# Kernel optimization log

Hardware: AMD Instinct MI355X
Metric: run time of the kernel (lower is better)

The kernel has to match this reference:

```python
"""Hybrid bidirectional encoder trunk (DEPTH layers) applied to two request batches with shared weights.

Each layer: pre-RMSNorm -> ONE combined input projection whose columns are partitioned into
[q | k | v | ssm-input | attention-gate | ssm-gate]. Branch A is a bidirectional S5-style MIMO
complex-diagonal state-space layer (32 groups of 16 channels, 64-dim complex state per group,
ZOH discretisation, associative scan forward and backward, sum of the two directions, + D*u, then
GELU and a GLU that projects to D_MODEL). Branch B is bidirectional grouped-query attention (16 q /
4 kv heads, head_dim 64) with per-head RMS-normalised q/k and 2-D axial rotary positions over the
token grid (row = t // GRID_W, col = t % GRID_W), swept in 128-query blocks, then projected to
D_MODEL. Branches are merged by per-channel sigmoid gates computed from the normalised input, then
one output projection adds to the residual. Then pre-RMSNorm squared-ReLU MLP (4*D_MODEL).

Inputs:  x_prompt (BATCH, SEQ, D_MODEL), x_sample (DEC_BATCH, DEC_SEQ, D_MODEL), weights stacked
         with a leading DEPTH axis.
Outputs: (y_prompt (BATCH, SEQ, D_MODEL), y_sample (DEC_BATCH, DEC_SEQ, D_MODEL)).
"""
import math
import jax, jax.numpy as jnp
from jax import lax

D_MODEL = 1024
BATCH = 16
SEQ = 4096
DEPTH = 2
DEC_BATCH = 2
DEC_SEQ = 8192

GRID_W = 64
N_Q_HEADS = 16
N_KV_HEADS = 4
HEAD_DIM = 64
Q_BLOCK = 128
ROPE_THETA = 10000.0
AXIS_DIM = HEAD_DIM // 2
Q_WIDTH = N_Q_HEADS * HEAD_DIM
KV_WIDTH = N_KV_HEADS * HEAD_DIM
SSM_WIDTH = 512
SSM_GROUP = 16
N_SSM_GROUPS = SSM_WIDTH // SSM_GROUP
SSM_STATE = 64
N_DIRECTIONS = 2
STEP_MIN = 1e-3
STEP_MAX = 1e-1
D_FF = 4 * D_MODEL
EPS = 1e-6
IN_WIDTH = Q_WIDTH + 2 * KV_WIDTH + SSM_WIDTH + 2 * D_MODEL
SPLIT_POINTS = (
    Q_WIDTH,
    Q_WIDTH + KV_WIDTH,
    Q_WIDTH + 2 * KV_WIDTH,
    Q_WIDTH + 2 * KV_WIDTH + SSM_WIDTH,
    Q_WIDTH + 2 * KV_WIDTH + SSM_WIDTH + D_MODEL,
)


def rms_norm(x, gain):
    xf = x.astype(jnp.float32)
    xf = xf * lax.rsqrt(jnp.mean(xf * xf, axis=-1, keepdims=True) + EPS)
    return (xf * gain.astype(jnp.float32)).astype(x.dtype)


def axial_rope_tables(seq_len):
    """cos/sin of shape (L, HEAD_DIM//2): first AXIS_DIM//2 pairs use the row index,
    the remaining pairs use the column index."""
    rows = seq_len // GRID_W
    row_idx = jnp.broadcast_to(jnp.arange(rows)[:, None], (rows, GRID_W)).reshape(seq_len)
    col_idx = jnp.broadcast_to(jnp.arange(GRID_W)[None, :], (rows, GRID_W)).reshape(seq_len)
    inv_freq = ROPE_THETA ** (-jnp.arange(0, AXIS_DIM, 2, dtype=jnp.float32) / AXIS_DIM)
    ang_r = row_idx.astype(jnp.float32)[:, None] * inv_freq[None, :]
    ang_c = col_idx.astype(jnp.float32)[:, None] * inv_freq[None, :]
    ang = jnp.concatenate([ang_r, ang_c], axis=-1)
    return jnp.cos(ang), jnp.sin(ang)


def apply_axial_rope(x, cos, sin):
    xf = x.astype(jnp.float32).reshape(*x.shape[:-1], HEAD_DIM // 2, 2)
    x1, x2 = xf[..., 0], xf[..., 1]
    c = cos[:, None, :]
    s = sin[:, None, :]
    out = jnp.stack([x1 * c - x2 * s, x1 * s + x2 * c], axis=-1).reshape(x.shape)
    return out.astype(x.dtype)


def gqa_attention(q, k, v):
    """Bidirectional GQA swept over 128-query blocks.
    q (B, L, Hq, Dh), k/v (B, L, Hkv, Dh) -> (B, L, Hq*Dh)."""
    b, l = q.shape[0], q.shape[1]
    rep = N_Q_HEADS // N_KV_HEADS
    n_blocks = l // Q_BLOCK
    qb = q.reshape(b, n_blocks, Q_BLOCK, N_KV_HEADS, rep, HEAD_DIM).transpose(1, 0, 2, 3, 4, 5)
    scale = HEAD_DIM ** -0.5

    def block(q_blk):
        s = jnp.einsum("bqgrd,bkgd->bgrqk", q_blk, k,
                       preferred_element_type=jnp.float32) * scale
        p = jax.nn.softmax(s, axis=-1)
        return jnp.einsum("bgrqk,bkgd->bqgrd", p.astype(v.dtype), v)

    o = lax.map(block, qb)
    return o.transpose(1, 0, 2, 3, 4, 5).reshape(b, l, Q_WIDTH)


def _linear_recurrence(e1, e2):
    a1, x1 = e1
    a2, x2 = e2
    return a1 * a2, a2 * x1 + x2


def s5_bidirectional(u, lam_re, lam_im, log_step, b_re, b_im, c_re, c_im, d_skip):
    """u (B, L, SSM_WIDTH); direction-stacked params: lam (2, G, P), log_step (2, G),
    b (2, G, P, 16), c (2, G, 16, P); d_skip (SSM_WIDTH,). Returns (B, L, SSM_WIDTH)."""
    bsz, l, _ = u.shape
    uf = u.astype(jnp.float32).reshape(bsz, l, N_SSM_GROUPS, SSM_GROUP)
    lam = lax.complex(lam_re.astype(jnp.float32), lam_im.astype(jnp.float32))
    step = jnp.exp(log_step.astype(jnp.float32))
    lam_bar = jnp.exp(lam * step[..., None])
    b = lax.complex(b_re.astype(jnp.float32), b_im.astype(jnp.float32))
    b_bar = ((lam_bar - 1.0) / lam)[..., None] * b
    c = lax.complex(c_re.astype(jnp.float32), c_im.astype(jnp.float32))

    def one_sequence(useq):
        ucx = useq.astype(jnp.complex64)
        outs = []
        for direction, rev in ((0, False), (1, True)):
            bu = jnp.einsum("gpc,lgc->lgp", b_bar[direction], ucx)
            a = jnp.broadcast_to(lam_bar[direction], bu.shape)
            _, h = lax.associative_scan(_linear_recurrence, (a, bu), reverse=rev, axis=0)
            outs.append(jnp.einsum("gcp,lgp->lgc", c[direction], h).real)
        return outs[0] + outs[1]

    y = lax.map(one_sequence, uf)
    y = y + d_skip.astype(jnp.float32).reshape(N_SSM_GROUPS, SSM_GROUP) * uf
    return y.reshape(bsz, l, SSM_WIDTH).astype(u.dtype)


def encoder_layer(x, cos, sin, norm_mix, w_in, q_norm, k_norm, w_attn_proj,
                  lam_re, lam_im, log_step, b_re, b_im, c_re, c_im, d_skip,
                  w_glu_a, w_glu_b, w_out, norm_mlp, w_ff1, w_ff2):
    bsz, l, _ = x.shape
    xn = rms_norm(x, norm_mix)
    proj = xn @ w_in
    q, k, v, u, g_attn, g_ssm = jnp.split(proj, SPLIT_POINTS, axis=-1)

    q = rms_norm(q.reshape(bsz, l, N_Q_HEADS, HEAD_DIM), q_norm)
    k = rms_norm(k.reshape(bsz, l, N_KV_HEADS, HEAD_DIM), k_norm)
    q = apply_axial_rope(q, cos, sin)
    k = apply_axial_rope(k, cos, sin)
    v = v.reshape(bsz, l, N_KV_HEADS, HEAD_DIM)
    attn_out = gqa_attention(q, k, v) @ w_attn_proj

    y = jax.nn.gelu(s5_bidirectional(u, lam_re, lam_im, log_step, b_re, b_im, c_re, c_im, d_skip))
    ssm_out = (y @ w_glu_a) * jax.nn.sigmoid(y @ w_glu_b)

    merged = jax.nn.sigmoid(g_attn) * attn_out + jax.nn.sigmoid(g_ssm) * ssm_out
    x = x + merged @ w_out

    h = rms_norm(x, norm_mlp)
    x = x + jnp.square(jax.nn.relu(h @ w_ff1)) @ w_ff2
    return x


def setup_inputs(seed: int = 0) -> dict:
    key = jax.random.key(seed)
    ks = jax.random.split(key, 24)
    f32 = jnp.float32

    def normal(k, shape, scale):
        return jax.random.normal(k, shape, f32) * scale

    n_idx = jnp.arange(SSM_STATE, dtype=f32)
    lam_shape = (DEPTH, N_DIRECTIONS, N_SSM_GROUPS, SSM_STATE)
    return {
        "x_prompt": jax.random.normal(ks[0], (BATCH, SEQ, D_MODEL), f32),
        "x_sample": jax.random.normal(ks[1], (DEC_BATCH, DEC_SEQ, D_MODEL), f32),
        "norm_mix": 1.0 + normal(ks[2], (DEPTH, D_MODEL), 0.02),
        "w_in": normal(ks[3], (DEPTH, D_MODEL, IN_WIDTH), D_MODEL ** -0.5),
        "q_norm": 1.0 + normal(ks[4], (DEPTH, HEAD_DIM), 0.02),
        "k_norm": 1.0 + normal(ks[5], (DEPTH, HEAD_DIM), 0.02),
        "w_attn_proj": normal(ks[6], (DEPTH, Q_WIDTH, D_MODEL), Q_WIDTH ** -0.5),
        "ssm_lambda_re": -0.5 + normal(ks[7], lam_shape, 0.01),
        "ssm_lambda_im": math.pi * n_idx + normal(ks[8], lam_shape, 0.01),
        "ssm_log_step": jax.random.uniform(ks[9], (DEPTH, N_DIRECTIONS, N_SSM_GROUPS), f32,
                                           math.log(STEP_MIN), math.log(STEP_MAX)),
        "ssm_b_re": normal(ks[10], (DEPTH, N_DIRECTIONS, N_SSM_GROUPS, SSM_STATE, SSM_GROUP), SSM_GROUP ** -0.5),
        "ssm_b_im": normal(ks[11], (DEPTH, N_DIRECTIONS, N_SSM_GROUPS, SSM_STATE, SSM_GROUP), SSM_GROUP ** -0.5),
        "ssm_c_re": normal(ks[12], (DEPTH, N_DIRECTIONS, N_SSM_GROUPS, SSM_GROUP, SSM_STATE), SSM_STATE ** -0.5),
        "ssm_c_im": normal(ks[13], (DEPTH, N_DIRECTIONS, N_SSM_GROUPS, SSM_GROUP, SSM_STATE), SSM_STATE ** -0.5),
        "ssm_d": normal(ks[14], (DEPTH, SSM_WIDTH), 1.0),
        "w_glu_a": normal(ks[15], (DEPTH, SSM_WIDTH, D_MODEL), SSM_WIDTH ** -0.5),
        "w_glu_b": normal(ks[16], (DEPTH, SSM_WIDTH, D_MODEL), SSM_WIDTH ** -0.5),
        "w_out": normal(ks[17], (DEPTH, D_MODEL, D_MODEL), D_MODEL ** -0.5),
        "norm_mlp": 1.0 + normal(ks[18], (DEPTH, D_MODEL), 0.02),
        "w_ff1": normal(ks[19], (DEPTH, D_MODEL, D_FF), D_MODEL ** -0.5),
        "w_ff2": normal(ks[20], (DEPTH, D_FF, D_MODEL), D_FF ** -0.5),
    }


def reference(x_prompt, x_sample, norm_mix, w_in, q_norm, k_norm, w_attn_proj,
              ssm_lambda_re, ssm_lambda_im, ssm_log_step, ssm_b_re, ssm_b_im,
              ssm_c_re, ssm_c_im, ssm_d, w_glu_a, w_glu_b, w_out, norm_mlp, w_ff1, w_ff2):
    def trunk(x):
        cos, sin = axial_rope_tables(x.shape[1])
        for i in range(DEPTH):
            x = encoder_layer(
                x, cos, sin, norm_mix[i], w_in[i], q_norm[i], k_norm[i], w_attn_proj[i],
                ssm_lambda_re[i], ssm_lambda_im[i], ssm_log_step[i], ssm_b_re[i], ssm_b_im[i],
                ssm_c_re[i], ssm_c_im[i], ssm_d[i], w_glu_a[i], w_glu_b[i], w_out[i],
                norm_mlp[i], w_ff1[i], w_ff2[i])
        return x

    y_prompt = trunk(x_prompt)
    y_sample = trunk(x_sample)
    return (y_prompt, y_sample)
```

## Files before the change

### kernel.hip

```cpp
#include <hip/hip_runtime.h>
#include <hip/hip_cooperative_groups.h>
#include <cstdio>
namespace cg = cooperative_groups;

typedef unsigned short u16;
typedef __attribute__((ext_vector_type(8))) short bf16x8;
typedef __attribute__((ext_vector_type(4))) float f32x4;
typedef __attribute__((ext_vector_type(16))) float f32x16;
typedef __attribute__((ext_vector_type(4))) unsigned u32x4;
typedef __attribute__((ext_vector_type(2))) unsigned u32x2;
typedef __attribute__((ext_vector_type(2))) float f32x2;
typedef __attribute__((ext_vector_type(2))) __bf16 bf16v2;

#define DI __device__ __forceinline__
#ifndef PROBE_MASK
#define PROBE_MASK 0
#endif
#ifndef STAGGER_SLEEP
#define STAGGER_SLEEP 0
#endif
#ifndef N_LAUNCH_MODE
#define N_LAUNCH_MODE 1
#endif

// ... 99 lines not shown
DI void stage_rc(int b, int& R, int& C) {
  int st = b / 1024, sb = b % 1024, swz = sb ^ (((sb >> 9) & 1) << 5);
  R = (st >> 1) * 16 + swz / 64; C = (st & 1) * 32 + (swz % 64) / 2;
}

typedef f32x4 AccT[2][2][4][2];

template <class Epi>
DI void gemm_tile(const u16* __restrict__ A, const u16* __restrict__ Bt, const int lda, const int ldb, const int gsB, const int tmB, const int K, Epi&& epi) {
  const int TID = opaque_tid();
  extern __shared__ __attribute__((aligned(16))) unsigned char smem[];
  u16* shm = (u16*)smem;
#define SA(b, h) (shm + ((b) * 2 + (h)) * GHT)
#define SB(b, h) (shm + (4 + (b) * 2 + (h)) * GHT)
  int R0, C0, R1, C1;
  stage_rc(TID * 16, R0, C0);
  stage_rc(TID * 16 + 8192, R1, C1);
  const unsigned voA0 = (unsigned)(R0 * lda + C0) * 2u, voA1 = (unsigned)(R1 * lda + C1) * 2u;
  const unsigned voB0 = (unsigned)(R0 * ldb + (C0 & 15) + (C0 >> 4) * gsB) * 2u, voB1 = (unsigned)(R1 * ldb + (C1 & 15) + (C1 >> 4) * gsB) * 2u;
  const int hA = GHALF * lda, hB = GHALF * ldb;
  const unsigned wid_u = __builtin_amdgcn_readfirstlane(TID >> 6);
#define STAGE_A(PTR, half, kt) do { const char* _g = sgpr_ptr((const char*)(A + (size_t)(half) * hA + (size_t)(kt) * GBK)); \
    char* _l = (char*)(PTR) + wid_u * 1024u; \
    GLDS(_g + voA0, _l); GLDS(_g + voA1, _l + 8192); } while (0)
#define STAGE_B(PTR, half, kt) do { const char* _g = sgpr_ptr((const char*)(Bt + (size_t)(half) * hB + (tmB ? (size_t)((((kt) >> 2) << 16) + (((kt) & 3) << 6)) : (size_t)(kt) * (size_t)(4 * gsB)))); \
    char* _l = (char*)(PTR) + wid_u * 1024u; \
    GLDS(_g + voB0, _l); GLDS(_g + voB1, _l + 8192); } while (0)
#define LDA(dst, b, h) for (int m = 0; m < 4; ++m) for (int k = 0; k < 2; ++k) \
    dst[m][k] = *reinterpret_cast<const bf16x8*>((char*)SA(b, h) + lds_byte(wr * 64 + m * 16 + fr, k * 32 + fq * 8))
#define LDB(dst, b, h) for (int n = 0; n < 2; ++n) for (int k = 0; k < 2; ++k) \
    dst[n][k] = *reinterpret_cast<const bf16x8*>((char*)SB(b, h) + lds_byte(wc * 32 + n * 16 + fr, k * 32 + fq * 8))
#define MMA(ai, bj, At, Bq) do { __builtin_amdgcn_s_setprio(1); \
    for (int m = 0; m < 4; ++m) for (int n = 0; n < 2; ++n) for (int k = 0; k < 2; ++k) \
      acc[ai][bj][m][n] = __builtin_amdgcn_mfma_f32_16x16x32_bf16(At[m][k], Bq[n][k], acc[ai][bj][m][n], 0, 0, 0); \
    __builtin_amdgcn_s_setprio(0); } while (0)

  const int wid = TID >> 6, lane = TID & 63, wr = wid >> 2, wc = wid & 3, fr = lane & 15, fq = lane >> 4;
  AccT acc;
#pragma unroll
  for (int a = 0; a < 2; ++a)
#pragma unroll
    for (int b = 0; b < 2; ++b)
#pragma unroll
      for (int m = 0; m < 4; ++m)
#pragma unroll
        for (int n = 0; n < 2; ++n) acc[a][b][m][n] = f32x4{0.f, 0.f, 0.f, 0.f};
  bf16x8 At[4][2], B0[2][2], B1[2][2];
  const int nt = K / GBK;
  STAGE_B(SB(0, 0), 0, 0); STAGE_A(SA(0, 0), 0, 0);
  STAGE_B(SB(0, 1), 1, 0); STAGE_A(SA(0, 1), 1, 0);
  if (wr == 1) BAR;
  WAIT_V(4); BAR;
  STAGE_B(SB(1, 0), 0, 1); STAGE_A(SA(1, 0), 0, 1); STAGE_B(SB(1, 1), 1, 1);
  WAIT_V(6); BAR;
  for (int t = 0; t < nt - 2; t += 2) {
    LDB(B0, 0, 0); SCHED; LDA(At, 0, 0); STAGE_A(SA(1, 1), 1, t + 1);
    WAIT_L(8); BAR; WAIT_L(0); MMA(0, 0, At, B0); BAR; SCHED;
    LDB(B1, 0, 1); STAGE_B(SB(0, 0), 0, t + 2);
    BAR; WAIT_L(0); MMA(0, 1, At, B1); BAR;
    LDA(At, 0, 1); STAGE_A(SA(0, 0), 0, t + 2);
    BAR; WAIT_L(0); MMA(1, 0, At, B0); BAR; SCHED;
    STAGE_B(SB(0, 1), 1, t + 2);
    WAIT_V(6); BAR; MMA(1, 1, At, B1); BAR;
    LDB(B0, 1, 0); SCHED; LDA(At, 1, 0); STAGE_A(SA(0, 1), 1, t + 2);
    WAIT_L(8); BAR; WAIT_L(0); MMA(0, 0, At, B0); BAR; SCHED;
    LDB(B1, 1, 1); STAGE_B(SB(1, 0), 0, t + 3);
    BAR; WAIT_L(0); MMA(0, 1, At, B1); BAR;
    LDA(At, 1, 1); STAGE_A(SA(1, 0), 0, t + 3);
    BAR; WAIT_L(0); MMA(1, 0, At, B0); BAR; SCHED;
    STAGE_B(SB(1, 1), 1, t + 3);
    WAIT_V(6); BAR; MMA(1, 1, At, B1); BAR;
  }
  { LDB(B0, 0, 0); LDA(At, 0, 0); STAGE_A(SA(1, 1), 1, nt - 1);
    BAR; WAIT_L(0); MMA(0, 0, At, B0); BAR;
    LDB(B1, 0, 1); BAR; WAIT_L(0); MMA(0, 1, At, B1); BAR;
    LDA(At, 0, 1); WAIT_V(4); BAR; WAIT_L(0); MMA(1, 0, At, B0); MMA(1, 1, At, B1); BAR; }
  { LDB(B0, 1, 0); LDA(At, 1, 0); WAIT_V(2); BAR; WAIT_L(0); MMA(0, 0, At, B0); BAR;
    LDB(B1, 1, 1); WAIT_V(0); BAR; WAIT_L(0); MMA(0, 1, At, B1); BAR;
    LDA(At, 1, 1); BAR; WAIT_L(0); MMA(1, 0, At, B0); MMA(1, 1, At, B1); BAR; }
  if (wr == 0) BAR;
  epi(acc);
#undef SA
#undef SB
}

template <class F>
DI void epi_for(AccT& acc, F&& f) {
  const int TID = opaque_tid();
  const int _wid = TID >> 6, _lane = TID & 63, _wr = _wid >> 2, _wc = _wid & 3, _fr = _lane & 15, _fq = _lane >> 4;
#pragma unroll
  for (int _ai = 0; _ai < 2; ++_ai)
#pragma unroll
    for (int _bj = 0; _bj < 2; ++_bj)
#pragma unroll
      for (int _m = 0; _m < 4; ++_m)
#pragma unroll
        for (int _n = 0; _n < 2; ++_n)
          f(_ai * 128 + _wr * 64 + _m * 16 + _fq * 4, _bj * 128 + _wc * 32 + _n * 16 + _fr, acc[_ai][_bj][_m][_n]);
}

DI void tile_map(int w, int ntn, int& tm, int& tn) {
  int xcd = w & 7, r = w >> 3;
  tn = r % ntn; tm = (r / ntn) * 8 + xcd;
}

DI void transpose_tile(const float* __restrict__ src, int N, u16* __restrict__ dst, int K, int tk, int tn, const float* __restrict__ gain) {
  const int TID = opaque_tid();
  extern __shared__ __attribute__((aligned(16))) unsigned char smem[];
  float* tile = (float*)smem;
  const int t = TID;
  {
    int rk = t >> 3, cs = (t & 7) * 8;
    const float4* s = (const float4*)(src + (size_t)(tk * 64 + rk) * N + tn * 64 + cs);
    float4 a = s[0], b = s[1];
    if (gain) { const float gk = gain[tk * 64 + rk]; a.x *= gk; a.y *= gk; a.z *= gk; a.w *= gk; b.x *= gk; b.y *= gk; b.z *= gk; b.w *= gk; }
    float* d = tile + rk * 65 + cs;
    d[0] = a.x; d[1] = a.y; d[2] = a.z; d[3] = a.w; d[4] = b.x; d[5] = b.y; d[6] = b.z; d[7] = b.w;
  }
  __syncthreads();
  {
    int n = t >> 3, ks = (t & 7) * 8;
    u32x4 o;
    o[0] = pk2(tile[(ks + 0) * 65 + n], tile[(ks + 1) * 65 + n]);
    o[1] = pk2(tile[(ks + 2) * 65 + n], tile[(ks + 3) * 65 + n]);
    o[2] = pk2(tile[(ks + 4) * 65 + n], tile[(ks + 5) * 65 + n]);
    o[3] = pk2(tile[(ks + 6) * 65 + n], tile[(ks + 7) * 65 + n]);
    *(u32x4*)(dst + (size_t)(tn * 64 + n) * K + tk * 64 + ks) = o;
  }
  __syncthreads();
}

DI void phase_prep_a(const P& p) {
  const int TID = opaque_tid();
  const int bid = blockIdx.x, nb = gridDim.x;
  for (int w = bid; w < 7680; w += nb) {
    int layer = w / 3840, r = w % 3840;
    const float* src; u16* dst; int K, N, tl; const float* gain = nullptr;
    if (r < 1024) { src = p.in[3] + (size_t)layer * 1024 * 4096; dst = (u16*)(p.ws + WS_WT_IN) + (size_t)layer * 4096 * 1024; K = 1024; N = 4096; tl = r; gain = p.in[2] + layer * 1024; }
    else if (r < 1280) { src = p.in[6] + (size_t)layer * 1024 * 1024; dst = (u16*)(p.ws + WS_WT_AP) + (size_t)layer * 1024 * 1024; K = 1024; N = 1024; tl = r - 1024; }
    else if (r < 1408) { src = p.in[15] + (size_t)layer * 512 * 1024; dst = (u16*)(p.ws + WS_WT_GA) + (size_t)layer * 1024 * 512; K = 512; N = 1024; tl = r - 1280; }
    else if (r < 1536) { src = p.in[16] + (size_t)layer * 512 * 1024; dst = (u16*)(p.ws + WS_WT_GB) + (size_t)layer * 1024 * 512; K = 512; N = 1024; tl = r - 1408; }
    else if (r < 1792) { src = p.in[17] + (size_t)layer * 1024 * 1024; dst = (u16*)(p.ws + WS_WT_OUT) + (size_t)layer * 1024 * 1024; K = 1024; N = 1024; tl = r - 1536; }
    else if (r < 2816) { src = p.in[19] + (size_t)layer * 1024 * 4096; dst = (u16*)(p.ws + WS_WT_FF1) + (size_t)layer * 4096 * 1024; K = 1024; N = 4096; tl = r - 1792; gain = p.in[18] + layer * 1024; }
    else { src = p.in[20] + (size_t)layer * 4096 * 1024; dst = (u16*)(p.ws + WS_WT_FF2) + (size_t)layer * 1024 * 4096; K = 4096; N = 1024; tl = r - 2816; }
    int ntn = N / 64;
    transpose_tile(src, N, dst, K, tl / ntn, tl % ntn, gain);
  }
  const int gtid = bid * 512 + TID, nth = nb * 512;
  float2* LP = (float2*)(p.ws + WS_LPOW);
  float2* BB = (float2*)(p.ws + WS_BBAR);
  for (int i = gtid; i < 8192; i += nth) {
    int lg = i >> 6;
    double step = exp((double)p.in[9][lg]);
    double lr = p.in[7][i], li = p.in[8][i];
    double zr = lr * step, zi = li * step;
    for (int tau = 0; tau <= 32; ++tau) {
      double e = exp(zr * tau), sn, cs;
      sincos_d(zi * tau, &sn, &cs);
      LP[(size_t)i * 33 + tau] = make_float2((float)(e * cs), (float)(e * sn));
    }
    double e = exp(zr), sn, cs;
    sincos_d(zi, &sn, &cs);
    double nr = e * cs - 1.0, ni = e * sn, den = lr * lr + li * li;
    double fr = (nr * lr + ni * li) / den, fi = (ni * lr - nr * li) / den;
    for (int ci = 0; ci < 16; ++ci) {
      double br = p.in[10][(size_t)i * 16 + ci], bi = p.in[11][(size_t)i * 16 + ci];
      BB[(size_t)i * 16 + ci] = make_float2((float)(fr * br - fi * bi), (float)(fr * bi + fi * br));
    }
  }
  float2* RP = (float2*)(p.ws + WS_ROPE);
  for (int i = gtid; i < 128 * 16; i += nth) {
    int pos = i >> 4, f = i & 15;
    double inv = exp(-(double)(2 * f) / 32.0 * 9.210340371976184);
    double sn, cs;
    sincos_d((double)pos * inv, &sn, &cs);
    RP[i] = make_float2((float)cs, (float)sn);
  }
}

DI void phase_prep_b(const P& p) {
  const int TID = opaque_tid();
  const int gtid = blockIdx.x * 512 + TID, nth = gridDim.x * 512;
  const float2* LP = (const float2*)(p.ws + WS_LPOW);
  const float2* BB = (const float2*)(p.ws + WS_BBAR);
  float* KT = (float*)(p.ws + WS_KTAB);
  const float* cre = p.in[12];
  const float* cim = p.in[13];
  for (int i = gtid; i < (1 << 20); i += nth) {
    int ci = i & 15, co = (i >> 4) & 15, tau = (i >> 8) & 31, lg = i >> 13;
    float s = 0.f;
    for (int pp = 0; pp < 64; ++pp) {
      float cr = cre[(size_t)(lg * 16 + co) * 64 + pp], cI = cim[(size_t)(lg * 16 + co) * 64 + pp];
      float2 l = LP[(size_t)(lg * 64 + pp) * 33 + tau];
      float2 b = BB[(size_t)(lg * 64 + pp) * 16 + ci];
      float xr = l.x * b.x - l.y * b.y, xi = l.x * b.y + l.y * b.x;
      s += cr * xr - cI * xi;
    }
    KT[i] = s;
  }
  u16* W1 = (u16*)(p.ws + WS_W1T);
  for (int i = gtid; i < (1 << 23); i += nth) {
    int k = i & 511, n = (i >> 9) & 255, g = (i >> 17) & 31, layer = i >> 22;
    int dir = n >> 7, pp = (n >> 1) & 63, ri = n & 1, s = k >> 4, ci = k & 15;
    int e = dir ? s : 31 - s;
    int lg = (layer * 2 + dir) * 32 + g;
    float2 l = LP[(size_t)(lg * 64 + pp) * 33 + e];
    float2 b = BB[(size_t)(lg * 64 + pp) * 16 + ci];
    float v = ri ? (l.x * b.y + l.y * b.x) : (l.x * b.x - l.y * b.y);
    W1[i] = f2bf(v);
  }
  u16* WY = (u16*)(p.ws + WS_WYT);
  for (int i = gtid; i < (1 << 23); i += nth) {
    int kk = i & 255, n = (i >> 8) & 511, g = (i >> 17) & 31, layer = i >> 22;
    int t = n >> 4, co = n & 15, dir = kk >> 7, pp = (kk >> 1) & 63, ri = kk & 1;
    int e = dir ? 32 - t : t + 1;
    int lg = (layer * 2 + dir) * 32 + g;
    float cr = cre[(size_t)(lg * 16 + co) * 64 + pp], cI = cim[(size_t)(lg * 16 + co) * 64 + pp];
    float2 l = LP[(size_t)(lg * 64 + pp) * 33 + e];
    float v = ri ? -(cr * l.y + cI * l.x) : (cr * l.x - cI * l.y);
    WY[((size_t)((layer * 32 + g) * 512 + n)) * ASTR + 512 + kk] = f2bf(v);
  }
}

DI void phase_prep_c(const P& p) {
  const int TID = opaque_tid();
#if PROBE_MASK & 64
  {
    u32x4* dst = (u32x4*)(p.ws + WS_FF);
    u32x4 z; z[0] = 1; z[1] = 2; z[2] = 3; z[3] = 4;
    for (unsigned i = blockIdx.x * 512 + TID; i < 640u * 65536u; i += gridDim.x * 512) { z[0] = i * 2654435761u; z[1] = z[0] ^ (i << 7); z[2] = z[1] * 40503u + i; z[3] = z[2] ^ z[0]; dst[i] = z; }
  }
#endif
  const int gtid = blockIdx.x * 512 + TID, nth = gridDim.x * 512;
  const float* KT = (const float*)(p.ws + WS_KTAB);
  u16* WY = (u16*)(p.ws + WS_WYT);
  for (int i = gtid; i < (1 << 21); i += nth) {
    int k8 = i & 63, n = (i >> 6) & 511, g = (i >> 15) & 31, layer = i >> 20;
    int t = n >> 4, co = n & 15, s = k8 >> 1, ci0 = (k8 & 1) * 8;
    int tau = t - s;
    float v[8];
    if (tau > 0) {
      const float* q = KT + ((((size_t)(layer * 2 + 0) * 32 + g) * 32 + tau) * 16 + co) * 16 + ci0;
#pragma unroll
      for (int j = 0; j < 8; ++j) v[j] = q[j];
    } else if (tau < 0) {
      const float* q = KT + ((((size_t)(layer * 2 + 1) * 32 + g) * 32 - tau) * 16 + co) * 16 + ci0;
#pragma unroll
      for (int j = 0; j < 8; ++j) v[j] = q[j];
    } else {
      const float* q0 = KT + ((((size_t)(layer * 2 + 0) * 32 + g) * 32) * 16 + co) * 16 + ci0;
      const float* q1 = KT + ((((size_t)(layer * 2 + 1) * 32 + g) * 32) * 16 + co) * 16 + ci0;
#pragma unroll
      for (int j = 0; j < 8; ++j) v[j] = q0[j] + q1[j];
    }
    u32x4 o;
    o[0] = pk2(v[0], v[1]); o[1] = pk2(v[2], v[3]); o[2] = pk2(v[4], v[5]); o[3] = pk2(v[6], v[7]);
    *(u32x4*)(WY + ((size_t)((layer * 32 + g) * 512 + n)) * ASTR + k8 * 8) = o;
  }
}

DI const float* xrow(const P& p, int layer, int tok) {
  if (layer == 0) return tok < NTP ? p.in[0] + (size_t)tok * 1024 : p.in[1] + (size_t)(tok - NTP) * 1024;
  return p.out + (size_t)tok * 1024;
}
DI void phase_convert(const P& p, const float* __restrict__ src0, const float* __restrict__ src1) {
  const int TID = opaque_tid();
  const int lane = TID & 63, wave = TID >> 6;
  u16* XN = (u16*)(p.ws + WS_XN);
  float* SSQ = (float*)(p.ws + WS_SSQ);
  for (int tok = blockIdx.x * 8 + wave; tok < NT; tok += gridDim.x * 8) {
    const float* x = tok < NTP ? src0 + (size_t)tok * 1024 : src1 + (size_t)(tok - NTP) * 1024;
    float4 v[4];
    float ss = 0.f;
#pragma unroll
    for (int i = 0; i < 4; ++i) {
      v[i] = *(const float4*)(x + i * 256 + lane * 4);
      ss += v[i].x * v[i].x + v[i].y * v[i].y + v[i].z * v[i].z + v[i].w * v[i].w;
    }
#pragma unroll
    for (int o = 32; o >= 1; o >>= 1) ss += __shfl_xor(ss, o);
    if (lane < 4) SSQ[(size_t)lane * NT + tok] = lane == 0 ? ss : 0.f;
#pragma unroll
    for (int i = 0; i < 4; ++i) {
      u32x2 o;
      o[0] = pk2(v[i].x, v[i].y);
      o[1] = pk2(v[i].z, v[i].w);
      *(u32x2*)(XN + (size_t)tok * 1024 + i * 256 + lane * 4) = o;
    }
  }
}

DI void phase_scan(const P& p, int layer) {
  const int TID = opaque_tid();
  const int gtid = blockIdx.x * 512 + TID, nth = gridDim.x * 512;
  const float2* LP = (const float2*)(p.ws + WS_LPOW);
  for (int i = gtid; i < 18 * 4096; i += nth) {
    int pp = i & 63, dir = (i >> 6) & 1, g = (i >> 7) & 31, seq = i >> 12;
    int c0 = seq < 16 ? seq * 128 : 2048 + (seq - 16) * 256;
    int nc = seq < 16 ? 128 : 256;
    float2 a = LP[(size_t)(((layer * 2 + dir) * 32 + g) * 64 + pp) * 33 + 32];
    const float2* S = (const float2*)(p.ws + WS_S) + ((size_t)(g * NCH + c0) * 256 + dir * 128 + pp * 2) / 2;
    unsigned* H = (unsigned*)((u16*)(p.ws + WS_ASSM) + (size_t)(g * NCH + c0) * ASTR + 512 + dir * 128 + pp * 2);
    float hr = 0.f, hi = 0.f;
    if (dir == 0) {
#pragma unroll 8
      for (int c = 0; c < nc; ++c) {
        H[(size_t)c * (ASTR / 2)] = pk2(hr, hi);
        float2 s = S[(size_t)c * 128];
        float nr = a.x * hr - a.y * hi + s.x;
        hi = a.x * hi + a.y * hr + s.y;
        hr = nr;
      }
    } else {
#pragma unroll 8
      for (int c = nc - 1; c >= 0; --c) {
        H[(size_t)c * (ASTR / 2)] = pk2(hr, hi);
        float2 s = S[(size_t)c * 128];
        float nr = a.x * hr - a.y * hi + s.x;
        hi = a.x * hi + a.y * hr + s.y;
        hr = nr;
      }
    }
  }
}

#define MFMA32(a, b, c) __builtin_amdgcn_mfma_f32_32x32x16_bf16((a), (b), (c), 0, 0, 0)
DI void attn_item(const P& pin, int seq_start, int L, int head, int qb) {
  const int TID = opaque_tid();
  struct { unsigned char* ws; } p;
  p.ws = pin.ws;
  asm volatile("" : "+s"(p.ws));
  extern __shared__ __attribute__((aligned(16))) unsigned char smem[];
  const u16* Q = (const u16*)(p.ws + WS_Q);
  const u16* KB = (const u16*)(p.ws + WS_K);
  const u16* VT = (const u16*)(p.ws + WS_VT);
  u16* O = (u16*)(p.ws + WS_ATTO);
  const int tid = TID, wave = tid >> 6, lane = tid & 63, r = lane & 31, h = lane >> 5;
  const int kvh = head >> 2;
  const int q0 = seq_start + qb * 512 + wave * 64;
  bf16x8 qf[2][4];
#pragma unroll
  for (int nt = 0; nt < 2; ++nt)
#pragma unroll
    for (int ds = 0; ds < 4; ++ds)
      qf[nt][ds] = *(const bf16x8*)(Q + (size_t)(q0 + nt * 32 + r) * 1024 + head * 64 + ds * 16 + h * 8);
#pragma unroll
  for (int nt = 0; nt < 2; ++nt)
#pragma unroll
    for (int ds = 0; ds < 4; ++ds) asm volatile("" ::"v"(qf[nt][ds]));
  const int srow = tid >> 3, spos = tid & 7, scc = spos ^ ((srow >> 1) & 7);
  const u16* kg = KB + ((size_t)kvh * NT + seq_start + srow) * 64 + scc * 8;
  const u16* vg = VT + (size_t)(kvh * 64 + srow) * NT + seq_start + scc * 8;
  unsigned char* ldst = smem + tid * 16;
  const int nkt = L >> 6;
  const int pr = ((r >> 4) * 16) + (((r >> 2) & 1) * 8) + (((r >> 3) & 1) * 4) + (r & 3);
  int koff[4];
#pragma unroll
  for (int ds = 0; ds < 4; ++ds) koff[ds] = pr * 128 + (((ds * 2 + h) ^ ((pr >> 1) & 7)) << 4);
  const int vxh = ((r >> 1) & 7) >> 1;
  const int vbase = 8192 + r * 128 + ((h ^ ((r >> 1) & 1)) << 4);

  f32x16 o[2][2];
#pragma unroll
  for (int a = 0; a < 2; ++a)
#pragma unroll
    for (int b = 0; b < 2; ++b)
#pragma unroll
      for (int j = 0; j < 16; ++j) o[a][b][j] = 0.f;
  float mrun[2] = {0.f, 0.f}, lrun[2] = {0.f, 0.f};

  GLDS(kg, ldst); GLDS(vg, ldst + 8192);
  GLDS(kg + 64 * 64, ldst + 16384); GLDS(vg + 64, ldst + 16384 + 8192);
  int bcur = 0;
  for (int t = 0; t < nkt; ++t) {
    if (t + 1 < nkt) { WAIT_V(2); } else { WAIT_V(0); }
    BAR;
    if (t + 2 < nkt) {
      int bn = bcur + 2; if (bn >= 3) bn -= 3;
      GLDS(kg + (size_t)(t + 2) * 64 * 64, ldst + bn * 16384);
      GLDS(vg + (t + 2) * 64, ldst + bn * 16384 + 8192);
    }
    const unsigned char* kb = smem + bcur * 16384;
#pragma unroll 1
    for (int kt = 0; kt < 2; ++kt) {
      bf16x8 kf[4], vf[2][2];
#pragma unroll
      for (int ds = 0; ds < 4; ++ds) kf[ds] = *(const bf16x8*)(kb + koff[ds] + kt * 4096);
#pragma unroll
      for (int s2 = 0; s2 < 2; ++s2)
#pragma unroll
        for (int mt = 0; mt < 2; ++mt) vf[s2][mt] = *(const bf16x8*)(kb + vbase + (((kt * 2 + s2) ^ vxh) << 5) + mt * 4096);
      f32x16 sc[2];
#pragma unroll
      for (int nt = 0; nt < 2; ++nt)
#pragma unroll
        for (int j = 0; j < 16; ++j) sc[nt][j] = -mrun[nt];
#pragma unroll
      for (int ds = 0; ds < 4; ++ds)
#pragma unroll
        for (int nt = 0; nt < 2; ++nt) sc[nt] = MFMA32(kf[ds], qf[nt][ds], sc[nt]);
      float mx[2];
#pragma unroll
      for (int nt = 0; nt < 2; ++nt) {
        float m0 = sc[nt][0];
#pragma unroll
        for (int j = 1; j < 16; ++j) m0 = fmaxf(m0, sc[nt][j]);
        mx[nt] = m0;
      }
      if (__any((fabsf(mx[0]) > 16.0f) | (fabsf(mx[1]) > 16.0f))) {
#pragma unroll
        for (int nt = 0; nt < 2; ++nt) {
          const float mp = fmaxf(mx[nt], __shfl_xor(mx[nt], 32));
          const float dm = (fabsf(mp) > 12.0f) ? mp : 0.0f;
          const float alpha = __builtin_amdgcn_exp2f(-dm);
          mrun[nt] += dm;
          lrun[nt] *= alpha;
#pragma unroll
          for (int j = 0; j < 16; ++j) sc[nt][j] -= dm;
#pragma unroll
          for (int mt = 0; mt < 2; ++mt)
#pragma unroll
            for (int j = 0; j < 16; ++j) o[mt][nt][j] *= alpha;
        }
      }
#pragma unroll
      for (int nt = 0; nt < 2; ++nt) {
        float sum = 0.f;
#pragma unroll
        for (int j = 0; j < 16; ++j) { float pv = __builtin_amdgcn_exp2f(sc[nt][j]); sc[nt][j] = pv; sum += pv; }
        lrun[nt] += sum;
      }
#pragma unroll
      for (int s2 = 0; s2 < 2; ++s2) {
        bf16x8 pf[2];
#pragma unroll
        for (int nt = 0; nt < 2; ++nt) {
          u32x4 pk;
#pragma unroll
          for (int i = 0; i < 4; ++i) pk[i] = pk2(sc[nt][s2 * 8 + 2 * i], sc[nt][s2 * 8 + 2 * i + 1]);
          pf[nt] = __builtin_bit_cast(bf16x8, pk);
        }
#pragma unroll
        for (int mt = 0; mt < 2; ++mt)
#pragma unroll
          for (int nt = 0; nt < 2; ++nt) o[mt][nt] = MFMA32(vf[s2][mt], pf[nt], o[mt][nt]);
      }
    }
    bcur = bcur + 1; if (bcur >= 3) bcur = 0;
  }
#pragma unroll
  for (int nt = 0; nt < 2; ++nt) {
    float l = lrun[nt] + __shfl_xor(lrun[nt], 32);
    float inv = 1.0f / l;
    const int tok = q0 + nt * 32 + r;
#pragma unroll
    for (int mt = 0; mt < 2; ++mt)
#pragma unroll
      for (int jg = 0; jg < 4; ++jg) {
        u32x2 ov;
        ov[0] = pk2(o[mt][nt][jg * 4 + 0] * inv, o[mt][nt][jg * 4 + 1] * inv);
        ov[1] = pk2(o[mt][nt][jg * 4 + 2] * inv, o[mt][nt][jg * 4 + 3] * inv);
        *(u32x2*)(O + (size_t)tok * 1024 + head * 64 + mt * 32 + jg * 8 + h * 4) = ov;
      }
  }
  WAIT_L(0);
  BAR;
}


enum { EK_Q = 0, EK_K, EK_V, EK_U, EK_S, EK_Y, EK_M0, EK_M1, EK_M2, EK_M3, EK_M4, EK_OUT, EK_FF1, EK_FF2 };
struct Job {
  const u16* A; const u16* Bt;
  int lda, ldb, gsB, tmB, K, kind, tm, tn, layer;
};

DI void stage_acc(AccT& acc, unsigned char* smem, const int tid, const int linear = 0) {
  const int wid = tid >> 6, lane = tid & 63, wr = wid >> 2, wc = wid & 3, fr = lane & 15, fq = lane >> 4;
#if PROBE_MASK
  if (linear) {
    int k = 0;
#pragma unroll
    for (int ai = 0; ai < 2; ++ai)
#pragma unroll
      for (int bj = 0; bj < 2; ++bj)
#pragma unroll
        for (int m = 0; m < 4; ++m)
#pragma unroll
          for (int n = 0; n < 2; ++n) {
            u32x2 w;
            w[0] = pk2(acc[ai][bj][m][n][0], acc[ai][bj][m][n][1]);
            w[1] = pk2(acc[ai][bj][m][n][2], acc[ai][bj][m][n][3]);
            *(u32x2*)(smem + tid * 8 + k * 4096) = w;
            ++k;
          }
    return;
  }
#endif
#pragma unroll
  for (int ai = 0; ai < 2; ++ai)
#pragma unroll
    for (int bj = 0; bj < 2; ++bj)
#pragma unroll
      for (int m = 0; m < 4; ++m)
#pragma unroll
        for (int n = 0; n < 2; ++n) {
          const int col = bj * 128 + wc * 32 + n * 16 + fr;
          const int row0 = ai * 128 + wr * 64 + m * 16 + fq * 4;
          u32x2 w;
          w[0] = pk2(acc[ai][bj][m][n][0], acc[ai][bj][m][n][1]);
          w[1] = pk2(acc[ai][bj][m][n][2], acc[ai][bj][m][n][3]);
          *(u32x2*)(smem + col * 512 + (((row0 >> 3) ^ (col & 31)) << 4) + ((row0 & 4) << 1)) = w;
        }
}
DI void unpack8(const u32x4 u, float* f) {
#pragma unroll
  for (int i = 0; i < 4; ++i) { f[2 * i] = __uint_as_float(u[i] << 16); f[2 * i + 1] = __uint_as_float(u[i] & 0xffff0000u); }
}
DI u32x4 pack8(const float* f) {
  u32x4 o;
#pragma unroll
  for (int i = 0; i < 4; ++i) o[i] = pk2(f[2 * i], f[2 * i + 1]);
  return o;
}

DI float tok_rstd(const unsigned char* ws, int tok) {
  const float* q = (const float*)(ws + WS_SSQ) + tok;
  return rsqrtf((q[0] + q[NT] + q[2 * NT] + q[3 * (size_t)NT]) * (1.0f / 1024.0f) + 1e-6f);
}
DI void run_epilogue(const P& pin, const Job& jb, AccT& acc) {
  extern __shared__ __attribute__((aligned(16))) unsigned char smem[];
  const int TID = opaque_tid();
  P p = pin;
  asm volatile("" : "+s"(p.ws), "+s"(p.out));
  const int tm = jb.tm, tn = jb.tn, layer = jb.layer & 255, kind = jb.kind;
  const int nit = (jb.layer & 256) ? 8 : (jb.layer & 512) ? 1 : (jb.layer & 1024) ? 0 : 16;
#if PROBE_MASK
  if (kind == -1) return;
  if (kind == -3) {
    u32x4 z; z[0] = acc[0][0][0][0][0] > 1e30f ? 1u : 0u; z[1] = 2; z[2] = 3; z[3] = 4;
    for (int it = 0; it < 16; ++it) {
      const int q = it * 512 + TID;
      *(u32x4*)((u16*)(p.ws + WS_FF) + (size_t)(tn * 256 + (q >> 5)) * 4096 + tm * 256 + (q & 31) * 8) = z;
    }
    return;
  }
#endif
  if (kind == EK_S) {
    float* Sg = (float*)(p.ws + WS_S) + (size_t)tn * 256 * 256;
    epi_for(acc, [&](const int row0, const int col, const f32x4 v) { *(f32x4*)(Sg + (size_t)col * 256 + row0) = v; });
    return;
  }
#if PROBE_MASK
  if (jb.layer & 16384) { if (acc[1][1][3][1][3] == 12345.678f) smem[TID] = 1; }
  if (!(jb.layer & 2048))
  for (int rep = (jb.layer & 8192) ? 4 : 1; rep > 0; --rep)
#endif
  stage_acc(acc, smem, TID, (jb.layer & 4096) ? 1 : 0);
  float* lrs = (float*)(smem + 131072);
  if ((kind <= EK_U || kind == EK_M2 || kind == EK_M3 || kind == EK_FF1) && TID < 256) lrs[TID] = tok_rstd(p.ws, tn * 256 + TID);
  __syncthreads();
#pragma unroll 2
  for (int it = 0; it < nit; ++it) {
    const int q = it * 512 + TID;
    int col = q >> 5, c = q & 31;
    if (kind == EK_U) { col = (q >> 1) & 255; c = ((q >> 9) << 1) | (q & 1); }
    const u32x4 sv = *(const u32x4*)(smem + col * 512 + ((c ^ (col & 31)) << 4));
    float f[8], r[8];
    unpack8(sv, f);
#if PROBE_MASK
    if (kind == -2) { if (f[0] > 1e30f) *(u32x4*)(p.ws + WS_FF) = sv; continue; }
#endif
    switch (kind) {
      case EK_Q: case EK_K: {
        const int tok = tn * 256 + col, hl = c >> 3, d0 = (c & 7) * 8;
        const float tr = lrs[col];
        float ss = 0.f;
#pragma unroll
        for (int i = 0; i < 8; ++i) { f[i] *= tr; ss += f[i] * f[i]; }
        ss += __shfl_xor(ss, 1); ss += __shfl_xor(ss, 2); ss += __shfl_xor(ss, 4);
        float rstd = rsqrtf(ss * (1.0f / 64.0f) + 1e-6f);
        if (kind == EK_Q) rstd *= 0.125f * 1.4426950408889634f;
        const float* gn = (kind == EK_Q ? p.in[4] : p.in[5]) + layer * 64 + d0;
        const f32x4 g0 = *(const f32x4*)gn, g1 = *(const f32x4*)(gn + 4);
        const int pos = tok < NTP ? (tok & 4095) : ((tok - NTP) & 8191);
        const int i0 = (c & 7) * 4;
        const float* rp = (const float*)(p.ws + WS_ROPE) + 2 * ((i0 < 16) ? (pos >> 6) * 16 + i0 : (pos & 63) * 16 + i0 - 16);
        const f32x4 cs0 = *(const f32x4*)rp, cs1 = *(const f32x4*)(rp + 4);
        const float x0 = f[0] * rstd * g0[0], x1 = f[1] * rstd * g0[1], x2 = f[2] * rstd * g0[2], x3 = f[3] * rstd * g0[3];
        const float x4 = f[4] * rstd * g1[0], x5 = f[5] * rstd * g1[1], x6 = f[6] * rstd * g1[2], x7 = f[7] * rstd * g1[3];
        r[0] = x0 * cs0[0] - x1 * cs0[1]; r[1] = x0 * cs0[1] + x1 * cs0[0];
        r[2] = x2 * cs0[2] - x3 * cs0[3]; r[3] = x2 * cs0[3] + x3 * cs0[2];
        r[4] = x4 * cs1[0] - x5 * cs1[1]; r[5] = x4 * cs1[1] + x5 * cs1[0];
        r[6] = x6 * cs1[2] - x7 * cs1[3]; r[7] = x6 * cs1[3] + x7 * cs1[2];
        u16* dst = (kind == EK_Q) ? (u16*)(p.ws + WS_Q) + (size_t)tok * 1024 + (tm * 4 + hl) * 64 + d0
                                  : (u16*)(p.ws + WS_K) + ((size_t)hl * NT + tok) * 64 + d0;
        *(u32x4*)dst = pack8(r);
      } break;
      case EK_V: {
        {
          const int tok0 = tn * 256 + c * 8;
#pragma unroll
          for (int i = 0; i < 8; ++i) r[i] = f[i] * lrs[c * 8 + i];
          *(u32x4*)((u16*)(p.ws + WS_VT) + (size_t)col * NT + tok0) = pack8(r);
        }
      } break;
      case EK_U: {
        const int tok = tn * 256 + col, g = (tm - 6) * 16 + (c >> 1);
        const float tr = lrs[col];
#pragma unroll
        for (int i = 0; i < 8; ++i) r[i] = f[i] * tr;
        *(u32x4*)((u16*)(p.ws + WS_ASSM) + ((size_t)g * NCH + (tok >> 5)) * ASTR + (tok & 31) * 16 + (c & 1) * 8) = pack8(r);
      } break;
      case EK_Y: {
        const int g = tn / 10, ch = (tn % 10) * 256 + col, r0 = tm * 256 + c * 8;
        const u32x4 uu = *(const u32x4*)((const u16*)(p.ws + WS_ASSM) + ((size_t)g * NCH + ch) * ASTR + r0);
        float u[8];
        unpack8(uu, u);
        const float* dsk = p.in[14] + layer * 512 + g * 16 + (c & 1) * 8;
        const f32x4 d0 = *(const f32x4*)dsk, d1 = *(const f32x4*)(dsk + 4);
#pragma unroll
        for (int i = 0; i < 4; ++i) { r[i] = gelu_tanh(f[i] + d0[i] * u[i]); r[4 + i] = gelu_tanh(f[4 + i] + d1[i] * u[4 + i]); }
        *(u32x4*)((u16*)(p.ws + WS_Y) + (size_t)g * NT * 16 + (size_t)ch * 512 + r0) = pack8(r);
      } break;
      case EK_M0: case EK_M1: case EK_M2: case EK_M3: case EK_M4: {
        const size_t o = (size_t)(tn * 256 + col) * 1024 + tm * 256 + c * 8;
        u16* t1 = (u16*)(p.ws + WS_Q) + o;
        u16* t2 = (u16*)(p.ws + WS_ASSM) + o;
        if (kind == EK_M2 || kind == EK_M3) {
          const float tr = lrs[col];
#pragma unroll
          for (int i = 0; i < 8; ++i) f[i] *= tr;
        }
        if (kind == EK_M0 || kind == EK_M3) {
#pragma unroll
          for (int i = 0; i < 8; ++i) r[i] = sigmoidf_(f[i]);
        } else {
          float a[8];
          unpack8(*(const u32x4*)t1, a);
          if (kind == EK_M1) {
#pragma unroll
            for (int i = 0; i < 8; ++i) r[i] = f[i] * a[i];
          } else if (kind == EK_M2) {
#pragma unroll
            for (int i = 0; i < 8; ++i) r[i] = sigmoidf_(f[i]) * a[i];
          } else {
            float b[8];
            unpack8(*(const u32x4*)t2, b);
#pragma unroll
            for (int i = 0; i < 8; ++i) r[i] = b[i] * f[i] + a[i];
          }
        }
        *(u32x4*)(kind == EK_M3 ? t2 : t1) = pack8(r);
      } break;
      case EK_OUT: case EK_FF2: {
        const int tok = tn * 256 + col, cc = tm * 256 + c * 8;
        const float* x = (kind == EK_OUT) ? xrow(p, layer, tok) + cc : p.out + (size_t)tok * 1024 + cc;
        float* o = p.out + (size_t)tok * 1024 + cc;
        const f32x4 x0 = *(const f32x4*)x, x1 = *(const f32x4*)(x + 4);
        f32x4 o0, o1;
        float ss = 0.f;
#pragma unroll
        for (int i = 0; i < 4; ++i) { o0[i] = x0[i] + f[i]; o1[i] = x1[i] + f[4 + i]; r[i] = o0[i]; r[4 + i] = o1[i]; ss += o0[i] * o0[i] + o1[i] * o1[i]; }
        *(f32x4*)o = o0; *(f32x4*)(o + 4) = o1;
        *(u32x4*)((u16*)(p.ws + WS_XN) + (size_t)tok * 1024 + cc) = pack8(r);
        ss += __shfl_xor(ss, 1); ss += __shfl_xor(ss, 2); ss += __shfl_xor(ss, 4); ss += __shfl_xor(ss, 8); ss += __shfl_xor(ss, 16);
        if (c == 0) ((float*)(p.ws + WS_SSQ))[(size_t)tm * NT + tok] = ss;
      } break;
      case EK_FF1: {
        const float tr = lrs[col];
#pragma unroll
        for (int i = 0; i < 8; ++i) { const float a = fmaxf(f[i] * tr, 0.f); r[i] = a * a; }
        *(u32x4*)((u16*)(p.ws + WS_FF) + ((size_t)(tn * 16 + tm) << 16) + col * 256 + c * 8) = pack8(r);
      } break;
    }
  }
  __syncthreads();
}

DI void make_job(const P& pin, int layer, int s, int w, int step, Job& jb) {
  struct { unsigned char* ws; } p;
  p.ws = pin.ws;
  asm volatile("" : "+s"(p.ws));
  const u16* XN = (const u16*)(p.ws + WS_XN);
  jb.layer = layer; jb.gsB = 16; jb.tmB = 0;
  if (s == 1) {
    int g = w / 10;
    jb.A = (const u16*)(p.ws + WS_W1T) + ((size_t)layer * 32 + g) * 256 * 512;
    jb.Bt = (const u16*)(p.ws + WS_ASSM) + (size_t)w * 256 * ASTR;
    jb.lda = 512; jb.ldb = ASTR; jb.K = 512; jb.kind = EK_S; jb.tm = 0; jb.tn = w;
    return;
  }
  if (s == 3) {
    int gc = w >> 1, rt = w & 1, g = gc / 10;
    jb.A = (const u16*)(p.ws + WS_WYT) + (((size_t)layer * 32 + g) * 512 + rt * 256) * ASTR;
    jb.Bt = (const u16*)(p.ws + WS_ASSM) + (size_t)gc * 256 * ASTR;
    jb.lda = ASTR; jb.ldb = ASTR; jb.K = ASTR; jb.kind = EK_Y; jb.tm = rt; jb.tn = gc;
    return;
  }
  const int nft = (s == 0) ? 8 : (s == 6) ? 16 : 4;
  int tt, ft; tile_map(w, nft, tt, ft);
  jb.tm = ft; jb.tn = tt;
  jb.lda = 1024; jb.ldb = 1024; jb.K = 1024;
  if (s == 0) {
    const u16* W = (const u16*)(p.ws + WS_WT_IN) + (size_t)layer * 4096 * 1024 + (size_t)ft * 256 * 1024;
    const u16* X = XN + (size_t)tt * 256 * 1024;
    if (ft == 5) { jb.A = X; jb.Bt = W; jb.kind = EK_V; }
    else { jb.A = W; jb.Bt = X; jb.kind = ft < 4 ? EK_Q : ft == 4 ? EK_K : EK_U; }
  } else if (s == 4) {
    jb.kind = EK_M0 + step;
    if (step < 2) {
      jb.A = (const u16*)(p.ws + (step == 0 ? WS_WT_GB : WS_WT_GA)) + (size_t)layer * 1024 * 512 + (size_t)ft * 256 * 512;
      jb.Bt = (const u16*)(p.ws + WS_Y) + (size_t)tt * 256 * 16;
      jb.lda = 512; jb.ldb = 16; jb.gsB = NT * 16; jb.K = 512;
    } else if (step < 4) {
      jb.A = (const u16*)(p.ws + WS_WT_IN) + (size_t)layer * 4096 * 1024 + (size_t)((step == 2 ? 3072 : 2048) + ft * 256) * 1024;
      jb.Bt = XN + (size_t)tt * 256 * 1024;
    } else {
      jb.A = (const u16*)(p.ws + WS_WT_AP) + (size_t)layer * 1024 * 1024 + (size_t)ft * 256 * 1024;
      jb.Bt = (const u16*)(p.ws + WS_ATTO) + (size_t)tt * 256 * 1024;
    }
  } else if (s == 5) {
    jb.A = (const u16*)(p.ws + WS_WT_OUT) + (size_t)layer * 1024 * 1024 + (size_t)ft * 256 * 1024;
    jb.Bt = (const u16*)(p.ws + WS_Q) + (size_t)tt * 256 * 1024; jb.kind = EK_OUT;
  } else if (s == 6) {
    jb.A = (const u16*)(p.ws + WS_WT_FF1) + (size_t)layer * 4096 * 1024 + (size_t)ft * 256 * 1024;
    jb.Bt = XN + (size_t)tt * 256 * 1024; jb.kind = EK_FF1;
  } else {
    jb.A = (const u16*)(p.ws + WS_WT_FF2) + (size_t)layer * 1024 * 4096 + (size_t)ft * 256 * 4096;
    jb.Bt = (const u16*)(p.ws + WS_FF) + ((size_t)tt * 16 << 16);
    jb.lda = 4096; jb.ldb = 256; jb.tmB = 1; jb.K = 4096; jb.kind = EK_FF2;
  }
}

DI void phase_jobs(const P& p, int layer, int s, int probe = 0) {
  int nitems, nsteps = 1, nattn = 0;
  switch (s) {
    case 0: nitems = 2560; break;
    case 1: nitems = 320; break;
    case 3: nitems = 3200; nattn = 2560; break;
    case 4: nitems = 1280; nsteps = 5; break;
    case 5: nitems = 1280; break;
    case 6: nitems = 5120; break;
    default: nitems = 1280; break;
  }
#if STAGGER_SLEEP
  if (s != 3) {
    const int slot = (blockIdx.x >> 3) & 31;
    for (int i = 0; i < slot; ++i) __builtin_amdgcn_s_sleep(STAGGER_SLEEP);
  }
#endif
// ... 120 lines not shown
```

Before: 11.19 ms.

## Software-pipeline attention QK/softmax across 128-key stages and batch SSM scan loads

The attention loop now stages 128 keys per triple-buffered shared-memory slot instead of 64. It interleaves the QK MFMA of the next 32-key subtile with the softmax and PV of the current one, so matrix work overlaps the exp/max math, and it corrects the pending scores when the running max shifts. Separately, the SSM scan loads 16 input chunks into registers before the serial recurrence, which hides global-load latency behind the dependent complex multiply chain. This costs more shared memory (96KB for three buffers) and more registers, which may reduce occupancy. It also assumes the key count is a multiple of 128.

```diff
diff --git a/kernel.hip b/kernel.hip
--- a/kernel.hip
+++ b/kernel.hip
@@ -425,22 +425,19 @@
     const float2* S = (const float2*)(p.ws + WS_S) + ((size_t)(g * NCH + c0) * 256 + dir * 128 + pp * 2) / 2;
     unsigned* H = (unsigned*)((u16*)(p.ws + WS_ASSM) + (size_t)(g * NCH + c0) * ASTR + 512 + dir * 128 + pp * 2);
     float hr = 0.f, hi = 0.f;
-    if (dir == 0) {
-#pragma unroll 8
-      for (int c = 0; c < nc; ++c) {
+    for (int cb = 0; cb < nc; cb += 16) {
+      float2 sv[16];
+#pragma unroll
+      for (int k = 0; k < 16; ++k) {
+        const int c = dir == 0 ? cb + k : nc - 1 - cb - k;
+        sv[k] = S[(size_t)c * 128];
+      }
+#pragma unroll
+      for (int k = 0; k < 16; ++k) {
+        const int c = dir == 0 ? cb + k : nc - 1 - cb - k;
         H[(size_t)c * (ASTR / 2)] = pk2(hr, hi);
-        float2 s = S[(size_t)c * 128];
-        float nr = a.x * hr - a.y * hi + s.x;
-        hi = a.x * hi + a.y * hr + s.y;
-        hr = nr;
-      }
-    } else {
-#pragma unroll 8
-      for (int c = nc - 1; c >= 0; --c) {
-        H[(size_t)c * (ASTR / 2)] = pk2(hr, hi);
-        float2 s = S[(size_t)c * 128];
-        float nr = a.x * hr - a.y * hi + s.x;
-        hi = a.x * hi + a.y * hr + s.y;
+        const float nr = a.x * hr - a.y * hi + sv[k].x;
+        hi = a.x * hi + a.y * hr + sv[k].y;
         hr = nr;
       }
     }
@@ -492,36 +489,43 @@
       for (int j = 0; j < 16; ++j) o[a][b][j] = 0.f;
   float mrun[2] = {0.f, 0.f}, lrun[2] = {0.f, 0.f};
 
-  GLDS(kg, ldst); GLDS(vg, ldst + 8192);
-  GLDS(kg + 64 * 64, ldst + 16384); GLDS(vg + 64, ldst + 16384 + 8192);
+
+#define ATT_STAGE(T, B) do { GLDS(kg + (size_t)(T) * 128 * 64, ldst + (B) * 32768); GLDS(vg + (T) * 128, ldst + (B) * 32768 + 8192); \
+    GLDS(kg + (size_t)(T) * 128 * 64 + 64 * 64, ldst + (B) * 32768 + 16384); GLDS(vg + (T) * 128 + 64, ldst + (B) * 32768 + 16384 + 8192); } while (0)
+  const int nst = nkt >> 1;
+  ATT_STAGE(0, 0);
+  ATT_STAGE(1, 1);
   int bcur = 0;
-  for (int t = 0; t < nkt; ++t) {
-    if (t + 1 < nkt) { WAIT_V(2); } else { WAIT_V(0); }
+  for (int st = 0; st < nst; ++st) {
+    if (st + 1 < nst) { WAIT_V(4); } else { WAIT_V(0); }
     BAR;
-    if (t + 2 < nkt) {
+    if (st + 2 < nst) {
       int bn = bcur + 2; if (bn >= 3) bn -= 3;
-      GLDS(kg + (size_t)(t + 2) * 64 * 64, ldst + bn * 16384);
-      GLDS(vg + (t + 2) * 64, ldst + bn * 16384 + 8192);
-    }
-    const unsigned char* kb = smem + bcur * 16384;
-#pragma unroll 1
-    for (int kt = 0; kt < 2; ++kt) {
-      bf16x8 kf[4], vf[2][2];
-#pragma unroll
-      for (int ds = 0; ds < 4; ++ds) kf[ds] = *(const bf16x8*)(kb + koff[ds] + kt * 4096);
+      ATT_STAGE(st + 2, bn);
+    }
+    const unsigned char* sbase = smem + bcur * 32768;
+    auto qk = [&](const int hx, f32x16 (&sc)[2]) {
+      const unsigned char* kb = sbase + (hx >> 1) * 16384 + (hx & 1) * 4096;
+      bf16x8 kf[4];
+#pragma unroll
+      for (int ds = 0; ds < 4; ++ds) kf[ds] = *(const bf16x8*)(kb + koff[ds]);
+#pragma unroll
+      for (int nt = 0; nt < 2; ++nt)
+#pragma unroll
+        for (int j = 0; j < 16; ++j) sc[nt][j] = -mrun[nt];
+#pragma unroll
+      for (int ds = 0; ds < 4; ++ds)
+#pragma unroll
+        for (int nt = 0; nt < 2; ++nt) sc[nt] = MFMA32(kf[ds], qf[nt][ds], sc[nt]);
+    };
+    auto sm_pv = [&](const int hx, f32x16 (&sc)[2], f32x16 (&pend)[2], const bool has_pend) {
+      const unsigned char* kb = sbase + (hx >> 1) * 16384;
+      const int kt = hx & 1;
+      bf16x8 vf[2][2];
 #pragma unroll
       for (int s2 = 0; s2 < 2; ++s2)
 #pragma unroll
         for (int mt = 0; mt < 2; ++mt) vf[s2][mt] = *(const bf16x8*)(kb + vbase + (((kt * 2 + s2) ^ vxh) << 5) + mt * 4096);
-      f32x16 sc[2];
-#pragma unroll
-      for (int nt = 0; nt < 2; ++nt)
-#pragma unroll
-        for (int j = 0; j < 16; ++j) sc[nt][j] = -mrun[nt];
-#pragma unroll
-      for (int ds = 0; ds < 4; ++ds)
-#pragma unroll
-        for (int nt = 0; nt < 2; ++nt) sc[nt] = MFMA32(kf[ds], qf[nt][ds], sc[nt]);
       float mx[2];
 #pragma unroll
       for (int nt = 0; nt < 2; ++nt) {
@@ -540,6 +544,10 @@
           lrun[nt] *= alpha;
 #pragma unroll
           for (int j = 0; j < 16; ++j) sc[nt][j] -= dm;
+          if (has_pend) {
+#pragma unroll
+            for (int j = 0; j < 16; ++j) pend[nt][j] -= dm;
+          }
 #pragma unroll
           for (int mt = 0; mt < 2; ++mt)
 #pragma unroll
@@ -568,7 +576,13 @@
 #pragma unroll
           for (int nt = 0; nt < 2; ++nt) o[mt][nt] = MFMA32(vf[s2][mt], pf[nt], o[mt][nt]);
       }
-    }
+    };
+    f32x16 sa[2], sb[2];
+    qk(0, sa);
+    qk(1, sb); sm_pv(0, sa, sb, true);
+    qk(2, sa); sm_pv(1, sb, sa, true);
+    qk(3, sb); sm_pv(2, sa, sb, true);
+    sm_pv(3, sb, sa, false);
     bcur = bcur + 1; if (bcur >= 3) bcur = 0;
   }
 #pragma unroll
```

After: 10.92 ms. 2.4% less time.
